# Kernel optimization log

Hardware: AMD Instinct MI355X
Metric: run time of the kernel (lower is better)

Reference implementation:

```python
import math
import jax, jax.numpy as jnp
from jax import lax

D_MODEL = 1024
BATCH = 8
SEQ = 2048
DEPTH = 2
DEC_BATCH = 32
DEC_SEQ = 4
PAST_LEN = 8192
PAGE_SIZE = 128

N_MIXERS = 2
N_NSA = (DEPTH + 1) // 2
N_GDN = DEPTH // 2
MEM_LEN = 256
HEAD_DIM = 64
NSA_HEADS = 12
NSA_KV_HEADS = 2
NSA_GROUP = NSA_HEADS // NSA_KV_HEADS
NSA_WIDTH = NSA_HEADS * HEAD_DIM
NSA_KV_COLS = NSA_KV_HEADS * HEAD_DIM
CMP_STRIDE = 16
CMP_BLOCK = 2 * CMP_STRIDE
CMP_HIDDEN = 128
SLC_BLOCK = 64
SLC_TOPN = 16
WINDOW = 512
SLC_QBLOCK = 64
WIN_QBLOCK = 128
GDN_HEADS = 6
GDN_DK = 128
GDN_DV = 128
GDN_WIDTH = GDN_HEADS * GDN_DV
GDN_CONV = 4
GDN_CONV_CH = 2 * GDN_HEADS * GDN_DK + GDN_HEADS * GDN_DV
GDN_CHUNK = 64
XA_HEADS = 4
XA_DIM = 64
XA_WIDTH = XA_HEADS * XA_DIM
MIX_WIDTH = NSA_WIDTH + XA_WIDTH
NSA_MIX_IN = NSA_WIDTH + 6 * NSA_KV_COLS + 3 * NSA_HEADS
NSA_IN = NSA_MIX_IN + XA_WIDTH
GDN_MIX_IN = GDN_CONV_CH + GDN_WIDTH + 2 * GDN_HEADS
GDN_IN = GDN_MIX_IN + XA_WIDTH
D_FF = 4 * D_MODEL
NORM_EPS = 1e-6
L2_EPS = 1e-6
NEG_INF = -1e30
FORCED = 1e9


def rms_norm(x, g):
    xf = x.astype(jnp.float32)
    y = xf * lax.rsqrt(jnp.mean(xf * xf, axis=-1, keepdims=True) + NORM_EPS)
    return (y * g.astype(jnp.float32)).astype(x.dtype)


def alibi_slopes():
    h = jnp.arange(1, NSA_HEADS + 1, dtype=jnp.float32)
    return jnp.exp2(-8.0 * h / NSA_HEADS).reshape(NSA_KV_HEADS, NSA_GROUP)


def masked_softmax(s, mask):
    return jax.nn.softmax(jnp.where(mask, s.astype(jnp.float32), NEG_INF), axis=-1)


def map_query_blocks(fn, T, qb, items):
    nb = -(-T // qb)
    pad = nb * qb - T
    split = []
    for a, ax in items:
        if pad:
            widths = [(0, 0)] * a.ndim
            widths[ax] = (0, pad)
            a = jnp.pad(a, widths, mode='edge')
        shp = a.shape
        a = a.reshape(shp[:ax] + (nb, qb) + shp[ax + 1:])
        split.append(jnp.moveaxis(a, ax, 0))
    out = jnp.moveaxis(lax.map(fn, tuple(split)), 0, 1)
    out = out.reshape((out.shape[0], nb * qb) + out.shape[3:])
    return out[:, :T]


def compress_blocks(kv, pe, w1, w2):
    B, L, KH, D = kv.shape
    c = kv.reshape(B, L // CMP_STRIDE, CMP_STRIDE, KH, D)
    blocks = jnp.concatenate([c[:, :-1], c[:, 1:]], axis=2) + pe[None, None, :, None, :]
    hid = jax.nn.silu(jnp.einsum('bnlkd,ldf->bnkf', blocks, w1))
    return jnp.einsum('bnkf,fd->bnkd', hid, w2)


def cmp_to_slc(nc, ns):
    start = jnp.arange(nc)[:, None] * CMP_STRIDE
    j = jnp.arange(ns)[None, :]
    return ((start < (j + 1) * SLC_BLOCK) & (start + CMP_BLOCK > j * SLC_BLOCK)).astype(jnp.float32)


def nsa_mix(q, pos, gates, kv_full, win_kv, win_pos0, pe_k, w1_k, w2_k, pe_v, w1_v, w2_v):
    B, T, H, D = q.shape
    L = kv_full.shape[1]
    dt = q.dtype
    f32 = jnp.float32
    slopes = alibi_slopes()
    qg = (q * D ** -0.5).reshape(B, T, NSA_KV_HEADS, NSA_GROUP, D)

    kc = compress_blocks(kv_full[:, :, 0], pe_k, w1_k, w2_k)
    vc = compress_blocks(kv_full[:, :, 1], pe_v, w1_v, w2_v)
    nc = kc.shape[1]
    cdist = pos[:, None] - (jnp.arange(nc) * CMP_STRIDE + CMP_BLOCK - 1)[None, :]
    cvis = cdist >= 0
    s = jnp.einsum('btkgd,bnkd->bkgtn', qg, kc).astype(f32) - slopes[:, :, None, None] * cdist.astype(f32)
    p_cmp = masked_softmax(s, cvis) * jnp.any(cvis, axis=-1, keepdims=True)
    o_cmp = jnp.einsum('bkgtn,bnkd->btkgd', p_cmp.astype(dt), vc)

    ns = L // SLC_BLOCK
    imp = jnp.einsum('bkgtn,nj->bktj', p_cmp, cmp_to_slc(nc, ns))
    blk = jnp.arange(ns)[None, :]
    cur = (pos // SLC_BLOCK)[:, None]
    forced = (blk == 0) | (blk == cur) | (blk == cur - 1)
    imp = jnp.where(forced, FORCED, jnp.where(blk <= cur, imp, NEG_INF))
    top_s, top_i = lax.top_k(imp, min(SLC_TOPN, ns))
    top_ok = top_s > 0.5 * NEG_INF

    kb = kv_full[:, :, 2].reshape(B, ns, SLC_BLOCK, NSA_KV_HEADS, D).transpose(0, 3, 1, 2, 4)
    vb = kv_full[:, :, 3].reshape(B, ns, SLC_BLOCK, NSA_KV_HEADS, D).transpose(0, 3, 1, 2, 4)
    gather = jax.vmap(jax.vmap(lambda blocks, idx: blocks[idx]))

    def slc_block(args):
        qb, pb, ib, okb = args
        ks = gather(kb, ib)
        vs = gather(vb, ib)
        kpos = ib[..., None] * SLC_BLOCK + jnp.arange(SLC_BLOCK)
        dist = pb[:, None, None] - kpos
        mask = ((dist >= 0) & okb[..., None])[:, :, None]
        sc = jnp.einsum('btkgd,bktnsd->bkgtns', qb, ks).astype(f32) - slopes[:, :, None, None, None] * dist[:, :, None].astype(f32)
        sh = sc.shape
        pr = masked_softmax(sc.reshape(sh[:4] + (-1,)), mask.reshape(mask.shape[:4] + (-1,)))
        return jnp.einsum('bkgtns,bktnsd->btkgd', pr.reshape(sh).astype(dt), vs)

    o_slc = map_query_blocks(slc_block, T, min(SLC_QBLOCK, T), [(qg, 1), (pos, 0), (top_i, 2), (top_ok, 2)])

    qw = min(WIN_QBLOCK, T)
    kvw = jnp.pad(win_kv, ((0, 0), (WINDOW, qw), (0, 0), (0, 0), (0, 0)))

    def win_block(args):
        qb, pb = args
        kv = lax.dynamic_slice_in_dim(kvw, pb[0] - win_pos0, WINDOW + qw, axis=1)
        kpos = pb[0] - WINDOW + jnp.arange(WINDOW + qw)
        dist = pb[:, None] - kpos[None, :]
        mask = (dist >= 0) & (dist < WINDOW) & (kpos >= win_pos0)[None, :]
        sc = jnp.einsum('btkgd,bskd->bkgts', qb, kv[:, :, 0]).astype(f32) - slopes[:, :, None, None] * dist.astype(f32)
        pr = masked_softmax(sc, mask)
        return jnp.einsum('bkgts,bskd->btkgd', pr.astype(dt), kv[:, :, 1])

    o_win = map_query_blocks(win_block, T, qw, [(qg, 1), (pos, 0)])

    g = gates.reshape(B, T, NSA_KV_HEADS, NSA_GROUP, 3)
    o = g[..., 0:1] * o_cmp + g[..., 1:2] * o_slc + g[..., 2:3] * o_win
    return o.reshape(B, T, H * D)


def nsa_layer_mix(proj, pos0, past, pe_k, w1_k, w2_k, pe_v, w1_v, w2_v):
    B, T, _ = proj.shape
    q = proj[..., :NSA_WIDTH].reshape(B, T, NSA_HEADS, HEAD_DIM)
    kv = proj[..., NSA_WIDTH:NSA_WIDTH + 6 * NSA_KV_COLS].reshape(B, T, 6, NSA_KV_HEADS, HEAD_DIM)
    gates = jax.nn.sigmoid(proj[..., NSA_WIDTH + 6 * NSA_KV_COLS:NSA_MIX_IN]).reshape(B, T, NSA_HEADS, 3)
    rows, win_new = kv[:, :, :4], kv[:, :, 4:]
    if past is None:
        full, win, win_pos0 = rows, win_new, pos0
    else:
        full = jnp.concatenate([past[0], rows], axis=1)
        win = jnp.concatenate([past[1], win_new], axis=1)
        win_pos0 = pos0 - past[1].shape[1]
    L = full.shape[1]
    Lp = -(-L // SLC_BLOCK) * SLC_BLOCK
    full = jnp.pad(full, ((0, 0), (0, Lp - L), (0, 0), (0, 0), (0, 0)))
    pos = pos0 + jnp.arange(T, dtype=jnp.int32)
    o = nsa_mix(q, pos, gates, full, win, win_pos0, pe_k, w1_k, w2_k, pe_v, w1_v, w2_v)
    return o, rows, win[:, -min(WINDOW, win.shape[1]):]


def chunked_gated_delta(q, k, v, g, beta, S0):
    B, T, H, DK = q.shape
    DV = v.shape[-1]
    f32 = jnp.float32
    C = min(GDN_CHUNK, T)
    nc = -(-T // C)
    pad = nc * C - T
    q = q.astype(f32)
    k = k.astype(f32)
    q = q * lax.rsqrt(jnp.sum(q * q, -1, keepdims=True) + L2_EPS) * DK ** -0.5
    k = k * lax.rsqrt(jnp.sum(k * k, -1, keepdims=True) + L2_EPS)

    def prep(a):
        a = a.astype(f32)
        a = jnp.pad(a, [(0, 0), (0, pad)] + [(0, 0)] * (a.ndim - 2))
        a = a.reshape((B, nc, C) + a.shape[2:])
        return jnp.moveaxis(jnp.moveaxis(a, 3, 2), 1, 0)

    q, k, v, g, beta = prep(q), prep(k), prep(v), prep(g), prep(beta)
    gc = jnp.cumsum(g, axis=-1)
    incl = jnp.tril(jnp.ones((C, C), bool))
    strict = jnp.tril(jnp.ones((C, C), bool), -1)
    decay = jnp.exp(jnp.where(incl, gc[..., :, None] - gc[..., None, :], NEG_INF))
    kb = k * beta[..., None]
    A = jnp.where(strict, jnp.einsum('nbhid,nbhjd->nbhij', kb, k) * decay, 0.0)
    rhs = jnp.concatenate([v * beta[..., None], kb * jnp.exp(gc)[..., None]], axis=-1)
    sol = lax.linalg.triangular_solve(A, rhs, left_side=True, lower=True, unit_diagonal=True)
    u, w = sol[..., :DV], sol[..., DV:]
    qk = jnp.where(incl, jnp.einsum('nbhid,nbhjd->nbhij', q, k) * decay, 0.0)

    def step(S, xs):
        qc, kc, uc, wc, gcc, qkc = xs
        v_new = uc - jnp.einsum('bhck,bhkv->bhcv', wc, S)
        o = jnp.einsum('bhck,bhkv->bhcv', qc * jnp.exp(gcc)[..., None], S) + jnp.einsum('bhij,bhjv->bhiv', qkc, v_new)
        gl = gcc[..., -1:]
        S = S * jnp.exp(gl)[..., None] + jnp.einsum('bhck,bhcv->bhkv', kc * jnp.exp(gl - gcc)[..., None], v_new)
        return S, o

    S, o = lax.scan(step, S0.astype(f32), (q, k, u, w, gc, qk))
    o = jnp.swapaxes(jnp.moveaxis(o, 0, 1), 2, 3).reshape(B, nc * C, H, DV)[:, :T]
    return o, S


def gdn_mix(proj, conv_buf, S0, conv_w, a_log, dt_bias, norm_g):
    B, T, _ = proj.shape
    f32 = jnp.float32
    qkv = proj[..., :GDN_CONV_CH]
    z = proj[..., GDN_CONV_CH:GDN_CONV_CH + GDN_WIDTH].reshape(B, T, GDN_HEADS, GDN_DV)
    b_raw = proj[..., GDN_CONV_CH + GDN_WIDTH:GDN_CONV_CH + GDN_WIDTH + GDN_HEADS]
# ... rest of the reference not shown
```

## Files before the change

kernel.hip:

```cpp
#include <hip/hip_runtime.h>
#include <hip/hip_cooperative_groups.h>
#include <cstdio>
#include <cstdint>
namespace cg = cooperative_groups;

typedef unsigned short bf16_t;
typedef short bf16x8 __attribute__((ext_vector_type(8)));
typedef float f32x4 __attribute__((ext_vector_type(4)));
typedef unsigned u32x4 __attribute__((ext_vector_type(4)));
typedef unsigned u32x2 __attribute__((ext_vector_type(2)));

constexpr int DM = 1024, NB = 8, SEQ = 2048, MP = NB * SEQ, DB = 32, DSEQ = 4, MS = DB * DSEQ, MT = MP + MS, MPAD = 16640;
constexpr int PAST = 8192, NPAGES = 64;
constexpr int NSA_IN = 1828, NSA_INP = 1920, GDN_IN = 3340, GDN_INP = 3456, DFF = 4096;
constexpr int MEMROWS = NB * 256;
constexpr int NT = 512;
constexpr float NEG_INF = -1e30f;

constexpr size_t O_Y = 0;
constexpr size_t O_NSAKV = 16908288;
constexpr size_t O_WINP = 25362432;
constexpr size_t O_WINS = 26411008;
constexpr size_t O_GSP = 30605312;
constexpr size_t O_GSS = 31391744;
// ... 1051 lines not shown
        }
        const int ne = br == 0 ? nun : 9;
#pragma unroll 1
        for (int e = w; e < ne; e += 8) {
            const float* kbase; int stride, nvalid, kpos0; bool on = true;
            if (br == 0) {
                const int ent = __builtin_amdgcn_readfirstlane(ulist[e]), j = ent & 0xff; on = ((ent >> (8 + t)) & 1) != 0; kpos0 = 64 * j; stride = 512;
                if (j < 128) { kbase = p.in[3] + ((size_t)pt[b * NPAGES + (j >> 1)] * 128 + (j & 1) * 64) * 512 + 256 + kvh * 64; nvalid = 64; }
                else { kbase = nsakv + ((size_t)MP + b * 4) * 512 + 256 + kvh * 64; nvalid = 4; }
            } else {
                stride = 256; kpos0 = PAST - 512 + 64 * e;
                if (e < 8) { kbase = p.in[4] + ((size_t)(b * 512 + 64 * e)) * 256 + kvh * 64; nvalid = 64; }
                else { kbase = (const float*)(p.ws + WS_WKV) + ((size_t)MP + b * 4) * 256 + kvh * 64; nvalid = 4; }
            }
            bf16x8 kf[4][2];
            s_load_k(kbase, stride, nvalid, kf, fr, fq);
            s_stage_v(kbase + 128, stride, nvalid, vt, lane);
            f32x4 s[2][4];
            s_qk(kf, qf, s);
            const int dist0 = qpos - kpos0 - 4 * fq;
#pragma unroll
            for (int mi = 0; mi < 2; ++mi)
#pragma unroll
                for (int kt = 0; kt < 4; ++kt)
#pragma unroll
                    for (int r = 0; r < 4; ++r) {
                        const int dist = dist0 - 16 * kt - r;
                        const bool ok = on && dist >= 0 && dist < (br == 0 ? 0x7fffffff : 512);
                        s[mi][kt][r] = ok ? s[mi][kt][r] - slope2[mi] * (float)dist : -INFINITY;
                    }
            f_softmax_step<2>(s, o, m, l);
            bf16x8 pf[2][2];
            f_cvt<2>(s, pf);
            f_pvf<2>(vt, pf, o, fr, fq);
            WSYNC();
        }
        __syncthreads();
#pragma unroll
        for (int mi = 0; mi < 2; ++mi) {
            float ls = l[mi]; ls += __shfl_xor(ls, 16); ls += __shfl_xor(ls, 32);
            if (fq == 0) { stat[(w * 32 + 16 * mi + fr) * 2] = m[mi]; stat[(w * 32 + 16 * mi + fr) * 2 + 1] = ls; }
#pragma unroll
            for (int dt = 0; dt < 4; ++dt) *(f32x4*)(part + ((size_t)(w * 32 + 16 * mi + fr)) * 64 + 16 * dt + 4 * fq) = o[mi][dt];
        }
        __syncthreads();
#pragma unroll
        for (int i = 0; i < 3; ++i) {
            const int idx = tid + 512 * i, row = idx >> 6, d = idx & 63;
            const int g = row < 16 ? (row >> 2) : 4 + ((row - 16) >> 2), tt = row & 3;
            float M = -1e30f;
#pragma unroll
            for (int ww = 0; ww < 8; ++ww) M = fmaxf(M, stat[(ww * 32 + row) * 2]);
            float L = 0.f, a = 0.f;
#pragma unroll
            for (int ww = 0; ww < 8; ++ww) { const float sc = fexp2(stat[(ww * 32 + row) * 2] - M); L += stat[(ww * 32 + row) * 2 + 1] * sc; a += part[(ww * 32 + row) * 64 + d] * sc; }
            outacc[i] += (a / L) * gates[((size_t)MP + b * 4 + tt) * 36 + (kvh * 6 + g) * 3 + 1 + br];
        }
        __syncthreads();
    }
#pragma unroll
    for (int i = 0; i < 3; ++i) {
        const int idx = tid + 512 * i, row = idx >> 6, d = idx & 63;
        const int g = row < 16 ? (row >> 2) : 4 + ((row - 16) >> 2), tt = row & 3;
        omix[((size_t)MP + b * 4 + tt) * DM + (kvh * 6 + g) * 64 + d] = (bf16_t)f2bf(outacc[i]);
    }
}

__device__ __forceinline__ void xattn_flash_item(const Prm& p, int b, int hd, int tb, int layer, unsigned char* smem) {
    int tid = threadIdx.x; asm volatile("" : "+v"(tid));
    const int lane = tid & 63, w = tid >> 6, fr = lane & 15, fq = lane >> 4;
    const bf16_t* XQB = (const bf16_t*)(p.ws + WS_XQB);
    const bf16_t* kbase = (const bf16_t*)(p.ws + WS_MEMKVB) + (size_t)(b * 2 + layer) * 256 * 512 + hd * 64;
    const bf16_t* vbase = kbase + 256;
    bf16_t* omix = (bf16_t*)(p.ws + WS_OMIX);
    const size_t tok0 = (size_t)b * SEQ + 256 * tb + 32 * w;
    bf16x8 qf[2][2];
#pragma unroll
    for (int mi = 0; mi < 2; ++mi)
#pragma unroll
        for (int ks = 0; ks < 2; ++ks) qf[mi][ks] = *(const bf16x8*)(XQB + (tok0 + 16 * mi + fr) * 256 + hd * 64 + ks * 32 + fq * 8);
    f32x4 o[2][4]; float m[2], l[2];
#pragma unroll
    for (int mi = 0; mi < 2; ++mi) {
        m[mi] = -1e30f; l[mi] = 0.f;
#pragma unroll
        for (int dt = 0; dt < 4; ++dt) o[mi][dt] = (f32x4){0.f, 0.f, 0.f, 0.f};
    }
    u32x4 rk, rv; unsigned koff, voff; f_offs(tid, 512, koff, voff);
    f_load(kbase, vbase, koff, voff, rk, rv);
    int buf = 0;
#pragma unroll 1
    for (int kb = 0; kb < 4; ++kb) {
        f_store(smem, buf, rk, rv, tid);
        __syncthreads();
        if (kb < 3) f_load(kbase + (size_t)(kb + 1) * 64 * 512, vbase + (size_t)(kb + 1) * 64 * 512, koff, voff, rk, rv);
        f32x4 s[2][4];
        f_qk<2>(f_sk(smem, buf), qf, s, fr, fq);
        f_softmax_step<2>(s, o, m, l);
        f_pv<2>(f_sv(smem, buf), s, o, fr, fq);
        buf ^= 1;
    }
#pragma unroll
    for (int mi = 0; mi < 2; ++mi) {
        float ls = l[mi]; ls += __shfl_xor(ls, 16); ls += __shfl_xor(ls, 32);
        const float inv = 1.f / ls;
#pragma unroll
        for (int dt = 0; dt < 4; ++dt) {
            const f32x4 v = o[mi][dt] * inv; u32x2 wv; wv.x = pk2(v.x, v.y); wv.y = pk2(v.z, v.w);
            *(u32x2*)(omix + (tok0 + 16 * mi + fr) * DM + 768 + hd * 64 + 16 * dt + 4 * fq) = wv;
        }
    }
    __syncthreads();
}

constexpr int C_RHS = 0;
constexpr int C_WT = 0, C_UT = 18432;
constexpr int C_AM = 65536;
constexpr int C_KB = 81920;
constexpr int C_QB = 99328;
constexpr int C_KT = 116736;
constexpr int C_QK = 135168;
constexpr int C_SC = 144384;
static_assert(C_SC + 1024 <= LDS_BYTES, "gdn chunk lds");
typedef const bf16x8* cfragp;
__device__ __forceinline__ bf16x8 ldf(const bf16_t* base, int row, int ld, int k) { return *(const bf16x8*)(base + row * ld + k); }

__device__ __forceinline__ void gdn_chunk_item(const Prm& p, int b, int h, int c, unsigned char* smem) {
    int tid = threadIdx.x; asm volatile("" : "+v"(tid));
    const int lane = tid & 63, w = __builtin_amdgcn_readfirstlane(tid >> 6), fr = lane & 15, fq = lane >> 4;
    float* RHS = (float*)(smem + C_RHS); float* AM = (float*)(smem + C_AM);
    bf16_t* KB = (bf16_t*)(smem + C_KB); bf16_t* QB_ = (bf16_t*)(smem + C_QB); bf16_t* KT = (bf16_t*)(smem + C_KT); bf16_t* QK = (bf16_t*)(smem + C_QK);
    bf16_t* WT = (bf16_t*)(smem + C_WT); bf16_t* UT = (bf16_t*)(smem + C_UT);
    float* sgc = (float*)(smem + C_SC); float* sbeta = sgc + 64; float* segc = sgc + 128; float* sekt = sgc + 192;
    const float* raw = (const float*)(p.ws + WS_QKVRAW);
    const float* cw = p.in[20];
    const int cid = (b * 6 + h) * 32 + c;
    const size_t tok0 = (size_t)b * SEQ + 64 * c;
    unsigned char* chk = p.ws + WS_CHK + (size_t)cid * CHK_BYTES;
    if (w == 0) {
        const float* ba = (const float*)(p.ws + WS_BA) + (tok0 + lane) * 12;
        const float bt = sigmoidf_(ba[h]);
        const float xx = ba[6 + h] + p.in[22][h];
        const float sp = fmaxf(xx, 0.f) + log1pf(expf(-fabsf(xx)));
        float g = -expf(p.in[21][h]) * sp;
#pragma unroll
        for (int off = 1; off < 64; off <<= 1) { const float v = __shfl_up(g, off); if (lane >= off) g += v; }
        const float gl = __shfl(g, 63);
        sgc[lane] = g; sbeta[lane] = bt; segc[lane] = expf(g); sekt[lane] = expf(gl - g);
        if (lane == 0) ((float*)(p.ws + WS_EGL))[cid] = expf(gl);
    }
    __syncthreads();
    {
        float act[3][2][8];
#pragma unroll
        for (int gi = 0; gi < 3; ++gi)
#pragma unroll
            for (int u = 0; u < 2; ++u) {
                const int col = gi * 768 + h * 128 + 64 * u + lane;
                const float w0 = cw[col], w1 = cw[2304 + col], w2 = cw[2 * 2304 + col], w3 = cw[3 * 2304 + col];
                const int t0 = 64 * c + 8 * w;
                const float* rp = raw + ((size_t)b * SEQ + t0) * 2304 + col;
                float x0 = t0 >= 3 ? rp[-3 * 2304] : 0.f, x1 = t0 >= 2 ? rp[-2 * 2304] : 0.f, x2 = t0 >= 1 ? rp[-2304] : 0.f;
#pragma unroll
                for (int i = 0; i < 8; ++i) {
                    const float x3 = rp[i * 2304];
                    const float a = w0 * x0 + w1 * x1 + w2 * x2 + w3 * x3;
                    act[gi][u][i] = siluf_(a);
                    x0 = x1; x1 = x2; x2 = x3;
                    if (t0 + i >= SEQ - 3) p.out[O_GCP + ((size_t)(b * 3 + (t0 + i - (SEQ - 3)))) * 2304 + col] = x3;
                }
            }
#pragma unroll
        for (int i = 0; i < 8; ++i) {
            const int tt = 8 * w + i;
            const float sq = wave_sum(act[0][0][i] * act[0][0][i] + act[0][1][i] * act[0][1][i]);
            const float sk = wave_sum(act[1][0][i] * act[1][0][i] + act[1][1][i] * act[1][1][i]);
            const float rq = rsqrtf(sq + 1e-6f) * 0.08838834764831845f, rk = rsqrtf(sk + 1e-6f);
            const float bt = sbeta[tt], eg = segc[tt], ek = sekt[tt];
#pragma unroll
            for (int u = 0; u < 2; ++u) {
                const int d = 64 * u + lane;
                const float qn = act[0][u][i] * rq, kn = act[1][u][i] * rk, vv = act[2][u][i];
                QB_[tt * 136 + d] = (bf16_t)f2bf(qn);
                KB[tt * 136 + d] = (bf16_t)f2bf(kn);
                KT[d * 72 + tt] = (bf16_t)f2bf(kn * ek);
                RHS[tt * 256 + d] = vv * bt;
                RHS[tt * 256 + 128 + d] = kn * bt * eg;
            }
        }
    }
    __syncthreads();
    {
        const int it = w & 3; const bool isqk = w >= 4;
        const bf16_t* Ab = isqk ? QB_ : KB;
        bf16x8 af[4];
#pragma unroll
        for (int ks = 0; ks < 4; ++ks) af[ks] = ldf(Ab, 16 * it + fr, 136, 32 * ks + 8 * fq);
#pragma unroll
        for (int jt = 0; jt < 4; ++jt) {
            f32x4 acc = (f32x4){0.f, 0.f, 0.f, 0.f};
            if (jt <= it) {
#pragma unroll
                for (int ks = 0; ks < 4; ++ks) acc = __builtin_amdgcn_mfma_f32_16x16x32_bf16(af[ks], ldf(KB, 16 * jt + fr, 136, 32 * ks + 8 * fq), acc, 0, 0, 0);
            }
            const int j = 16 * jt + fr; const float gj = sgc[j];
#pragma unroll
            for (int r = 0; r < 4; ++r) {
                const int i = 16 * it + 4 * fq + r;
                const float dec = expf(fminf(sgc[i] - gj, 0.f));
                if (!isqk) AM[j * 64 + i] = (j < i) ? sbeta[i] * acc[r] * dec : 0.f;
                else QK[i * 72 + j] = (bf16_t)f2bf((j <= i) ? acc[r] * dec : 0.f);
            }
        }
    }
    __syncthreads();
    if (tid < 256) {
#pragma unroll 1
        for (int blk = 0; blk < 4; ++blk) {
            float xb[16];
#pragma unroll
            for (int ii = 0; ii < 16; ++ii) xb[ii] = RHS[(16 * blk + ii) * 256 + tid];
#pragma unroll 1
            for (int j = 0; j < 16 * blk; ++j) {
                const float xj = RHS[j * 256 + tid];
                const float* ar = AM + j * 64 + 16 * blk;
#pragma unroll
                for (int i4 = 0; i4 < 4; ++i4) { const f32x4 av = *(const f32x4*)(ar + 4 * i4); xb[4 * i4] -= av.x * xj; xb[4 * i4 + 1] -= av.y * xj; xb[4 * i4 + 2] -= av.z * xj; xb[4 * i4 + 3] -= av.w * xj; }
            }
#pragma unroll
            for (int jj = 0; jj < 15; ++jj) {
                const float* ar = AM + (16 * blk + jj) * 64 + 16 * blk;
#pragma unroll
                for (int ii = jj + 1; ii < 16; ++ii) xb[ii] -= ar[ii] * xb[jj];
            }
#pragma unroll
            for (int ii = 0; ii < 16; ++ii) RHS[(16 * blk + ii) * 256 + tid] = xb[ii];
        }
    }
    {
        float x[64];
        if (tid < 256) {
#pragma unroll
            for (int i = 0; i < 64; ++i) x[i] = RHS[i * 256 + tid];
        }
        __syncthreads();
        if (tid < 256) {
            bf16_t* dst = (tid < 128) ? UT + tid * 72 : WT + (tid - 128) * 72;
#pragma unroll
            for (int i8 = 0; i8 < 8; ++i8) {
                u32x4 wv; wv.x = pk2(x[8 * i8], x[8 * i8 + 1]); wv.y = pk2(x[8 * i8 + 2], x[8 * i8 + 3]); wv.z = pk2(x[8 * i8 + 4], x[8 * i8 + 5]); wv.w = pk2(x[8 * i8 + 6], x[8 * i8 + 7]);
                *(u32x4*)(dst + 8 * i8) = wv;
            }
        }
    }
    __syncthreads();
    {
        bf16_t* Mf = (bf16_t*)chk; bf16_t* Qf = (bf16_t*)(chk + 32768); bf16_t* Nf = (bf16_t*)(chk + 49152); bf16_t* Of = (bf16_t*)(chk + 81920);
        {
            const bf16x8 b0 = ldf(KT, 16 * w + fr, 72, 8 * fq), b1 = ldf(KT, 16 * w + fr, 72, 32 + 8 * fq);
#pragma unroll
            for (int bt = 0; bt < 8; ++bt) {
                f32x4 acc = __builtin_amdgcn_mfma_f32_16x16x32_bf16(ldf(WT, 16 * bt + fr, 72, 8 * fq), b0, (f32x4){0.f, 0.f, 0.f, 0.f}, 0, 0, 0);
                acc = __builtin_amdgcn_mfma_f32_16x16x32_bf16(ldf(WT, 16 * bt + fr, 72, 32 + 8 * fq), b1, acc, 0, 0, 0);
                u32x2 wv; wv.x = pk2(-acc.x, -acc.y); wv.y = pk2(-acc.z, -acc.w);
                *(u32x2*)(Mf + ((size_t)((w * 4 + (bt >> 1)) * 64 + lane)) * 8 + 4 * (bt & 1)) = wv;
            }
        }
        {
            const bf16x8 b0 = ldf(UT, 16 * w + fr, 72, 8 * fq), b1 = ldf(UT, 16 * w + fr, 72, 32 + 8 * fq);
#pragma unroll
            for (int at = 0; at < 8; ++at) {
                f32x4 acc = __builtin_amdgcn_mfma_f32_16x16x32_bf16(ldf(KT, 16 * at + fr, 72, 8 * fq), b0, (f32x4){0.f, 0.f, 0.f, 0.f}, 0, 0, 0);
                acc = __builtin_amdgcn_mfma_f32_16x16x32_bf16(ldf(KT, 16 * at + fr, 72, 32 + 8 * fq), b1, acc, 0, 0, 0);
                u32x2 wv; wv.x = pk2(acc.x, acc.y); wv.y = pk2(acc.z, acc.w);
                *(u32x2*)(Nf + ((size_t)((w * 8 + at) * 64 + lane)) * 4) = wv;
            }
#pragma unroll
            for (int it = 0; it < 4; ++it) {
                f32x4 acc = __builtin_amdgcn_mfma_f32_16x16x32_bf16(ldf(QK, 16 * it + fr, 72, 8 * fq), b0, (f32x4){0.f, 0.f, 0.f, 0.f}, 0, 0, 0);
                acc = __builtin_amdgcn_mfma_f32_16x16x32_bf16(ldf(QK, 16 * it + fr, 72, 32 + 8 * fq), b1, acc, 0, 0, 0);
                u32x2 wv; wv.x = pk2(acc.x, acc.y); wv.y = pk2(acc.z, acc.w);
                *(u32x2*)(Of + ((size_t)((w * 4 + it) * 64 + lane)) * 4) = wv;
            }
        }
        {
            const int it = w & 3;
            const bf16x8 b0 = ldf(QK, 16 * it + fr, 72, 8 * fq), b1 = ldf(QK, 16 * it + fr, 72, 32 + 8 * fq);
            const int i = 16 * it + fr; const float eg = segc[i];
#pragma unroll
            for (int a4 = 0; a4 < 4; ++a4) {
                const int at = 4 * (w >> 2) + a4;
                f32x4 acc = __builtin_amdgcn_mfma_f32_16x16x32_bf16(ldf(WT, 16 * at + fr, 72, 8 * fq), b0, (f32x4){0.f, 0.f, 0.f, 0.f}, 0, 0, 0);
                acc = __builtin_amdgcn_mfma_f32_16x16x32_bf16(ldf(WT, 16 * at + fr, 72, 32 + 8 * fq), b1, acc, 0, 0, 0);
                const u32x2 qv = *(const u32x2*)(QB_ + i * 136 + 16 * at + 4 * fq);
                const float q0 = __builtin_bit_cast(float, qv.x << 16), q1 = __builtin_bit_cast(float, qv.x & 0xffff0000u), q2 = __builtin_bit_cast(float, qv.y << 16), q3 = __builtin_bit_cast(float, qv.y & 0xffff0000u);
                u32x2 wv; wv.x = pk2(q0 * eg - acc.x, q1 * eg - acc.y); wv.y = pk2(q2 * eg - acc.z, q3 * eg - acc.w);
                *(u32x2*)(Qf + ((size_t)((it * 4 + (at >> 1)) * 64 + lane)) * 8 + 4 * (at & 1)) = wv;
            }
        }
    }
    __syncthreads();
}

__device__ __forceinline__ void gdn_scan_item(const Prm& p, int b, int h, unsigned char* smem) {
    int tid = threadIdx.x; asm volatile("" : "+v"(tid));
    const int lane = tid & 63, w = __builtin_amdgcn_readfirstlane(tid >> 6), fr = lane & 15, fq = lane >> 4;
    const int cid0 = (b * 6 + h) * 32;
    const unsigned char* chk0 = p.ws + WS_CHK + (size_t)cid0 * CHK_BYTES;
    const float* egl = (const float*)(p.ws + WS_EGL) + cid0;
    float* go = (float*)(p.ws + WS_GO);
    const size_t tok0 = (size_t)b * SEQ;
    f32x4 S[8];
#pragma unroll
    for (int at = 0; at < 8; ++at) S[at] = (f32x4){0.f, 0.f, 0.f, 0.f};
    u32x4 st[6];
#pragma unroll
    for (int i = 0; i < 6; ++i) st[i] = *(const u32x4*)(chk0 + (size_t)(tid + 512 * i) * 16);
#pragma unroll 1
    for (int c = 0; c < 32; ++c) {
        unsigned char* buf = smem + (c & 1) * 49152;
#pragma unroll
        for (int i = 0; i < 6; ++i) *(u32x4*)(buf + (size_t)(tid + 512 * i) * 16) = st[i];
        __syncthreads();
        const unsigned char* chk = chk0 + (size_t)c * CHK_BYTES;
        if (c + 1 < 32) {
#pragma unroll
            for (int i = 0; i < 6; ++i) st[i] = *(const u32x4*)(chk + CHK_BYTES + (size_t)(tid + 512 * i) * 16);
        }
        u32x2 nf[8], of[4];
#pragma unroll
        for (int at = 0; at < 8; ++at) nf[at] = *(const u32x2*)(chk + 49152 + ((size_t)((w * 8 + at) * 64 + lane)) * 8);
#pragma unroll
        for (int it = 0; it < 4; ++it) of[it] = *(const u32x2*)(chk + 81920 + ((size_t)((w * 4 + it) * 64 + lane)) * 8);
        const float eg = egl[c];
        bf16x8 sf[4];
#pragma unroll
        for (int ks = 0; ks < 4; ++ks) {
            u32x4 wv; wv.x = pk2(S[2 * ks].x, S[2 * ks].y); wv.y = pk2(S[2 * ks].z, S[2 * ks].w); wv.z = pk2(S[2 * ks + 1].x, S[2 * ks + 1].y); wv.w = pk2(S[2 * ks + 1].z, S[2 * ks + 1].w);
            sf[ks] = __builtin_bit_cast(bf16x8, wv);
        }
        const bf16x8* mfr = (const bf16x8*)buf + lane;
        const bf16x8* qfr = (const bf16x8*)(buf + 32768) + lane;
#pragma unroll
        for (int it = 0; it < 4; ++it) {
            f32x4 acc;
            acc.x = __builtin_bit_cast(float, of[it].x << 16); acc.y = __builtin_bit_cast(float, of[it].x & 0xffff0000u);
            acc.z = __builtin_bit_cast(float, of[it].y << 16); acc.w = __builtin_bit_cast(float, of[it].y & 0xffff0000u);
#pragma unroll
            for (int ks = 0; ks < 4; ++ks) acc = __builtin_amdgcn_mfma_f32_16x16x32_bf16(qfr[64 * (it * 4 + ks)], sf[ks], acc, 0, 0, 0);
            float* gp = go + (tok0 + 64 * c + 16 * it + 4 * fq) * 768 + h * 128 + 16 * w + fr;
            gp[0] = acc.x; gp[768] = acc.y; gp[2 * 768] = acc.z; gp[3 * 768] = acc.w;
        }
#pragma unroll
        for (int at = 0; at < 8; ++at) {
            f32x4 acc;
            acc.x = S[at].x * eg + __builtin_bit_cast(float, nf[at].x << 16); acc.y = S[at].y * eg + __builtin_bit_cast(float, nf[at].x & 0xffff0000u);
            acc.z = S[at].z * eg + __builtin_bit_cast(float, nf[at].y << 16); acc.w = S[at].w * eg + __builtin_bit_cast(float, nf[at].y & 0xffff0000u);
#pragma unroll
            for (int ks = 0; ks < 4; ++ks) acc = __builtin_amdgcn_mfma_f32_16x16x32_bf16(mfr[64 * (at * 4 + ks)], sf[ks], acc, 0, 0, 0);
            S[at] = acc;
        }
    }
    float* sout = p.out + O_GSP + ((size_t)(b * 6 + h)) * 16384;
#pragma unroll
    for (int at = 0; at < 8; ++at)
#pragma unroll
        for (int r = 0; r < 4; ++r) sout[(16 * at + 4 * fq + r) * 128 + 16 * w + fr] = S[at][r];
    __threadfence();
    __syncthreads();
    const float* z = (const float*)(p.ws + WS_Z);
    const float* ng = p.in[23];
    bf16_t* omix = (bf16_t*)(p.ws + WS_OMIX);
    for (int tt = w; tt < SEQ; tt += 8) {
        const size_t tok = tok0 + tt;
        const float o0 = __builtin_nontemporal_load(go + tok * 768 + h * 128 + lane), o1 = __builtin_nontemporal_load(go + tok * 768 + h * 128 + 64 + lane);
        const float ss = wave_sum(o0 * o0 + o1 * o1);
        const float rs = rsqrtf(ss * (1.f / 128.f) + 1e-6f);
        const float z0 = z[tok * 768 + h * 128 + lane], z1 = z[tok * 768 + h * 128 + 64 + lane];
        omix[tok * DM + h * 128 + lane] = (bf16_t)f2bf(o0 * rs * ng[lane] * siluf_(z0));
        omix[tok * DM + h * 128 + 64 + lane] = (bf16_t)f2bf(o1 * rs * ng[64 + lane] * siluf_(z1));
    }
    __syncthreads();
}

__global__ void __launch_bounds__(NT) mega(Prm p) {
    extern __shared__ __attribute__((aligned(16))) unsigned char smem[];
    cg::grid_group grid = cg::this_grid();
    const int G = gridDim.x, NGW = G * 8;
#define PHASE_PRO \
    int tid = threadIdx.x; asm volatile("" : "+v"(tid)); \
    const int lane = tid & 63, wid = tid >> 6, gw = blockIdx.x * 8 + wid; (void)lane; (void)gw; \
    unsigned char* ws = p.ws; asm volatile("" : "+s"(ws)); \
    float* rowss = (float*)(ws + WS_ROWSS); float* rowss_mem = rowss + 5 * MPAD; (void)rowss_mem; \
    bf16_t* xg = (bf16_t*)(ws + WS_XG); bf16_t* omix = (bf16_t*)(ws + WS_OMIX); float* X = (float*)(ws + WS_X); bf16_t* hid = (bf16_t*)(ws + WS_HID); \
    (void)xg; (void)omix; (void)X; (void)hid;
#ifndef PH_MASK
#define PH_MASK 0x7fff
#endif
#define IN(k) (((PH_MASK >> (k)) & 1) && p.ph_lo <= (k) && (k) < p.ph_hi)
#define SYNC(k) do { if (IN(k) && IN((k) + 1)) grid.sync(); } while (0)

    if (IN(0)) {
        PHASE_PRO
        float* scr = (float*)smem + wid * (64 * 33);
        int base = 0;
#define TR(Wp, K_, N_, Np_, dst_) do { const int nblk = (Np_) / 32, items = ((K_) / 64) * nblk; int first = gw - (base % NGW); if (first < 0) first += NGW; \
        for (int it = first; it < items; it += NGW) transpose_item((Wp), (K_), (N_), (bf16_t*)(ws + (dst_)), scr, it, nblk, lane); base += items; } while (0)
        TR(p.in[12], DM, NSA_IN, NSA_INP, WS_WT_NSA);
        TR(p.in[19], DM, GDN_IN, GDN_INP, WS_WT_GDN);
        TR(p.in[24], DM, DM, DM, WS_WT_OUT);
        TR(p.in[24] + (size_t)DM * DM, DM, DM, DM, WS_WT_OUT + (size_t)DM * DM * 2);
        TR(p.in[26], DM, DFF, DFF, WS_WT_UP);
        TR(p.in[26] + (size_t)DM * DFF, DM, DFF, DFF, WS_WT_UP + (size_t)DM * DFF * 2);
        TR(p.in[27], DFF, DM, DM, WS_WT_DOWN);
        TR(p.in[27] + (size_t)DM * DFF, DFF, DM, DM, WS_WT_DOWN + (size_t)DM * DFF * 2);
        TR(p.in[11], DM, 512, 512, WS_WT_MEM);
        TR(p.in[11] + (size_t)DM * 512, DM, 512, 512, WS_WT_MEM + (size_t)DM * 512 * 2);
        TR(p.in[14], 2048, 128, 128, WS_WT_C1);
        TR(p.in[17], 2048, 128, 128, WS_WT_C1 + (size_t)2048 * 128 * 2);
#undef TR
        for (int r = gw; r < MT; r += NGW) {
            const float* xr = r < MP ? p.in[0] + (size_t)r * DM : p.in[1] + (size_t)(r - MP) * DM;
            const float s = row_scale_bf16(xr, p.in[9], xg + (size_t)r * DM, lane);
            if (lane == 0) { rowss[r] = s; rowss[MPAD + r] = 0.f; rowss[2 * MPAD + r] = 0.f; rowss[3 * MPAD + r] = 0.f; rowss[4 * MPAD + r] = 0.f; }
        }
        for (int r = gw; r < MEMROWS; r += NGW) {
            const float* xr = p.in[2] + (size_t)r * DM;
            const float s = row_scale_bf16(xr, p.in[10], (bf16_t*)(ws + WS_MEMG) + (size_t)r * DM, lane);
            (void)row_scale_bf16(xr, p.in[10] + DM, (bf16_t*)(ws + WS_MEMG) + (size_t)(MEMROWS + r) * DM, lane);
            if (lane == 0) rowss_mem[r] = s;
        }
        for (int it = gw; it < 256; it += NGW) {
            const int j = it >> 7, f = it & 127;
            const float* pe = p.in[j ? 16 : 13]; const float* w1 = p.in[j ? 17 : 14];
            float s = 0.f;
            for (int k = lane; k < 2048; k += 64) s += pe[k] * w1[(size_t)k * 128 + f];
            s = wave_sum(s);
            if (lane == 0) ((float*)(ws + WS_CBIAS))[it] = s;
        }
        {
            const f32x4* src = (const f32x4*)p.in[4]; f32x4* dst = (f32x4*)(p.out + O_WINS);
            const int total = DB * 508 * 64;
            for (int i = blockIdx.x * NT + tid; i < total; i += G * NT) { const int b = i / (508 * 64), r = i % (508 * 64); dst[(size_t)b * 512 * 64 + r] = src[(size_t)b * 512 * 64 + 4 * 64 + r]; }
        }
    }
    SYNC(0);

    if (IN(1)) {
        PHASE_PRO
        constexpr int T_IN = 65 * 15, T_MEM = 2 * 8 * 4, T_CS = 2 * 128;
        for (int t = blockIdx.x; t < T_IN + T_MEM + T_CS; t += G) {
            if (t < T_IN) {
                ALPlain al{xg, DM};
                EpiNsaIn ep{rowss, (float*)(ws + WS_Q0), p.out + O_NSAKV, (float*)(ws + WS_WKV), (float*)(ws + WS_GATES), (float*)(ws + WS_XQ), p.out + O_WINP, p.out + O_WINS, (bf16_t*)(ws + WS_QB), (bf16_t*)(ws + WS_KVB), (bf16_t*)(ws + WS_XQB)};
                gemm_tile(smem, al, (const bf16_t*)(ws + WS_WT_NSA), DM, t / 15, t % 15, ep);
            } else if (t < T_IN + T_MEM) {
                const int u = t - T_IN, layer = u >> 5, r = u & 31;
                ALPlain al{(const bf16_t*)(ws + WS_MEMG) + (size_t)layer * MEMROWS * DM, DM};
                EpiMem ep{rowss_mem, p.out + O_MEMKV, layer, (bf16_t*)(ws + WS_MEMKVB)};
                gemm_tile(smem, al, (const bf16_t*)(ws + WS_WT_MEM) + (size_t)layer * 512 * DM, DM, r >> 2, r & 3, ep);
            } else {
                const int u = t - T_IN - T_MEM, j = u >> 7, tm = u & 127;
                ALCmp al{p.in[3], (const int*)p.in[8], j, 1};
                EpiCmp1 ep{(const float*)(ws + WS_CBIAS) + j * 128, (float*)(ws + WS_CHID) + ((size_t)j * CROWS + CROWS_P) * 128};
                gemm_tile(smem, al, (const bf16_t*)(ws + WS_WT_C1) + (size_t)j * 128 * 2048, 2048, tm, 0, ep);
            }
        }
    }
    SYNC(1);

    if (IN(2)) {
        PHASE_PRO
        for (int t = blockIdx.x; t < 16; t += G) {
            const int j = t >> 3, tm = t & 7;
            ALCmp al{p.out + O_NSAKV, nullptr, j, 0};
            EpiCmp1 ep{(const float*)(ws + WS_CBIAS) + j * 128, (float*)(ws + WS_CHID) + ((size_t)j * CROWS) * 128};
            gemm_tile(smem, al, (const bf16_t*)(ws + WS_WT_C1) + (size_t)j * 128 * 2048, 2048, tm, 0, ep);
        }
        __syncthreads();
        for (int it = blockIdx.x; it < 256; it += G) xattn_flash_item(p, it >> 5, (it >> 3) & 3, it & 7, 0, smem);
        __syncthreads();
        float* wl = (float*)smem + wid * 320;
        for (int tok = MP + gw; tok < MT; tok += NGW) xattn_item(p, tok, 0, wl, lane);
    }
    SYNC(2);

    if (IN(3)) {
        PHASE_PRO
        for (int r = gw; r < 2 * CROWS; r += NGW) {
            const int j = r / CROWS;
            const float* hrow = (const float*)(ws + WS_CHID) + (size_t)r * 128;
            const float* w2 = p.in[j ? 18 : 15];
            float o = 0.f;
            for (int f = 0; f < 128; ++f) o += hrow[f] * w2[f * 64 + lane];
            ((float*)(ws + WS_KC))[(size_t)r * 64 + lane] = o;
            const int rr = r % CROWS;
            if (rr < CROWS_P) ((bf16_t*)(ws + WS_KCB))[((size_t)j * CROWS_P + rr) * 64 + lane] = (bf16_t)f2bf(o);
        }
    }
    SYNC(3);

    if (IN(4)) {
        PHASE_PRO
        for (int rd = 0; rd * G < 512; ++rd) {
            const int k = (rd & 1) ? (rd + 1) * G - 1 - (int)blockIdx.x : rd * G + (int)blockIdx.x;
            if (k < 0 || k >= 512) continue;
            nsa_flash_item(p, (k & 15) >> 1, k & 1, 31 - (k >> 4), smem);
        }
        __syncthreads();
        for (int it = blockIdx.x; it < 64; it += G) nsa_sample_item(p, it >> 1, it & 1, smem);
    }
    SYNC(4);

    if (IN(5)) {
        PHASE_PRO
        for (int t = blockIdx.x; t < 65 * 8; t += G) {
            ALPlain al{omix, DM};
            EpiRes ep{p.in[0], p.in[1], X, xg, p.in[25], rowss + MPAD};
            gemm_tile(smem, al, (const bf16_t*)(ws + WS_WT_OUT), DM, t >> 3, t & 7, ep);
        }
    }
    SYNC(5);
    if (IN(6)) {
        PHASE_PRO
        for (int t = blockIdx.x; t < 65 * 32; t += G) {
            ALPlain al{xg, DM};
            EpiUp ep{rowss + MPAD, hid};
            gemm_tile(smem, al, (const bf16_t*)(ws + WS_WT_UP), DM, t >> 5, t & 31, ep);
        }
    }
    SYNC(6);
    if (IN(7)) {
        PHASE_PRO
        for (int t = blockIdx.x; t < 65 * 8; t += G) {
            ALPlain al{hid, DFF};
            EpiRes ep{X, X + (size_t)MP * DM, X, xg, p.in[9] + DM, rowss + 2 * MPAD};
            gemm_tile(smem, al, (const bf16_t*)(ws + WS_WT_DOWN), DFF, t >> 3, t & 7, ep);
        }
    }
    SYNC(7);
    if (IN(8)) {
        PHASE_PRO
        for (int t = blockIdx.x; t < 65 * 27; t += G) {
            ALPlain al{xg, DM};
            EpiGdnIn ep{rowss + 2 * MPAD, (float*)(ws + WS_QKVRAW), (float*)(ws + WS_Z), (float*)(ws + WS_BA), (float*)(ws + WS_XQ), (bf16_t*)(ws + WS_XQB)};
            gemm_tile(smem, al, (const bf16_t*)(ws + WS_WT_GDN), DM, t / 27, t % 27, ep);
        }
    }
    SYNC(8);
    if (IN(9)) {
        PHASE_PRO
        for (int tok = MP + gw; tok < MT; tok += NGW) gdn_prep_item(p, tok, lane);
        __syncthreads();
        for (int it = blockIdx.x; it < 1536; it += G) gdn_chunk_item(p, it / 192, (it / 32) % 6, it % 32, smem);
        __syncthreads();
        for (int it = blockIdx.x; it < 256; it += G) xattn_flash_item(p, it >> 5, (it >> 3) & 3, it & 7, 1, smem);
        __syncthreads();
        float* wl = (float*)smem + wid * 320;
        for (int tok = MP + gw; tok < MT; tok += NGW) xattn_item(p, tok, 1, wl, lane);
    }
    SYNC(9);
    if (IN(10)) {
        PHASE_PRO
        for (int it = blockIdx.x; it < 48 + 192; it += G) { if (it < 48) gdn_scan_item(p, it / 6, it % 6, smem); else gdn_rec_item(p, it, smem); }
    }
    SYNC(10);
    if (IN(11)) {
        PHASE_PRO
        for (int t = blockIdx.x; t < 65 * 8; t += G) {
            ALPlain al{omix, DM};
            EpiRes ep{X, X + (size_t)MP * DM, X, xg, p.in[25] + DM, rowss + 3 * MPAD};
            gemm_tile(smem, al, (const bf16_t*)(ws + WS_WT_OUT) + (size_t)DM * DM, DM, t >> 3, t & 7, ep);
        }
    }
    SYNC(11);
    if (IN(12)) {
        PHASE_PRO
        for (int t = blockIdx.x; t < 65 * 32; t += G) {
            ALPlain al{xg, DM};
            EpiUp ep{rowss + 3 * MPAD, hid};
            gemm_tile(smem, al, (const bf16_t*)(ws + WS_WT_UP) + (size_t)DM * DFF, DM, t >> 5, t & 31, ep);
        }
    }
    SYNC(12);
    if (IN(13)) {
        PHASE_PRO
        for (int t = blockIdx.x; t < 65 * 8; t += G) {
            ALPlain al{hid, DFF};
            EpiRes ep{X, X + (size_t)MP * DM, X, xg, nullptr, rowss + 4 * MPAD};
            gemm_tile(smem, al, (const bf16_t*)(ws + WS_WT_DOWN) + (size_t)DM * DFF, DFF, t >> 3, t & 7, ep);
        }
    }
    SYNC(13);
    if (IN(14)) {
        PHASE_PRO
        const float* gf = p.in[28];
        for (int r = gw; r < MT; r += NGW) {
            const f32x4* xr = (const f32x4*)(X + (size_t)r * DM);
            f32x4 v[4]; float s = 0.f;
#pragma unroll
            for (int j = 0; j < 4; ++j) { v[j] = xr[lane + 64 * j]; s += v[j].x * v[j].x + v[j].y * v[j].y + v[j].z * v[j].z + v[j].w * v[j].w; }
            s = wave_sum(s);
            const float rs = rsqrtf(s * (1.f / DM) + 1e-6f);
            f32x4* yo = (f32x4*)(p.out + O_Y + (size_t)r * DM);
#pragma unroll
            for (int j = 0; j < 4; ++j) { const f32x4 gv = *((const f32x4*)gf + lane + 64 * j); yo[lane + 64 * j] = v[j] * rs * gv; }
        }
    }
#undef IN
#undef SYNC
}

constexpr int N_PHASES = 15;

extern "C" void kernel_launch(void* const* d_in, const int* in_sizes, int n_in, void* d_out, int out_size, void* d_ws, size_t ws_size, hipStream_t stream) {
    static int grid = 0;
    if (grid == 0) {
        int dev = 0, cus = 0, per_cu = 0;
        if (n_in != 29 || ws_size < WS_END) { fprintf(stderr, "kernel_launch: unexpected n_in %d / ws %zu (need %zu)\n", n_in, ws_size, (size_t)WS_END); grid = -1; return; }
        hipGetDevice(&dev);
        hipDeviceGetAttribute(&cus, hipDeviceAttributeMultiprocessorCount, dev);
        if (hipFuncSetAttribute((const void*)mega, hipFuncAttributeMaxDynamicSharedMemorySize, LDS_BYTES) != hipSuccess) { fprintf(stderr, "hipFuncSetAttribute failed\n"); grid = -1; return; }
        hipOccupancyMaxActiveBlocksPerMultiprocessor(&per_cu, (const void*)mega, NT, LDS_BYTES);
        if (per_cu < 1) { fprintf(stderr, "occupancy query returned %d\n", per_cu); grid = -1; return; }
        if (per_cu > 2) per_cu = 2;
        grid = cus * per_cu;
        fprintf(stderr, "kernel_launch: grid %d (%d per CU)\n", grid, per_cu);
    }
    if (grid < 0) return;
    Prm p{};
    for (int i = 0; i < 29; ++i) p.in[i] = (const float*)d_in[i];
    p.out = (float*)d_out; p.ws = (unsigned char*)d_ws; p.ph_lo = 0; p.ph_hi = N_PHASES;
    void* args[] = {&p};
    hipError_t e = hipLaunchCooperativeKernel((const void*)mega, dim3(grid), dim3(NT), args, LDS_BYTES, stream);
    if (e != hipSuccess) fprintf(stderr, "cooperative launch failed: %s (grid %d)\n", hipGetErrorString(e), grid);
}
```

Baseline: 3.868 ms.

## Fuse GDN output RMSNorm and gating into the chunk scan loop

The scan loop no longer writes per-chunk outputs to a global fp32 buffer and re-reads them in a separate normalization pass. Each wave now reduces squared outputs across lanes into a double-buffered LDS partial-sum array, and one iteration later finishes the RMSNorm, gate and SiLU(z) and writes bf16 output directly. This removes a global fp32 write/read round trip and a threadfence, and overlaps the epilogue with the next chunk. In exchange it adds shuffles, extra LDS traffic, a 33rd loop iteration and strided z loads inside the critical scan loop.

```diff
diff --git a/kernel.hip b/kernel.hip
--- a/kernel.hip
+++ b/kernel.hip
@@ -1377,26 +1377,51 @@
     __syncthreads();
 }
 
+constexpr int SC_PART = 98304;
+static_assert(SC_PART + 4096 <= LDS_BYTES, "scan lds");
 __device__ __forceinline__ void gdn_scan_item(const Prm& p, int b, int h, unsigned char* smem) {
     int tid = threadIdx.x; asm volatile("" : "+v"(tid));
     const int lane = tid & 63, w = __builtin_amdgcn_readfirstlane(tid >> 6), fr = lane & 15, fq = lane >> 4;
     const int cid0 = (b * 6 + h) * 32;
     const unsigned char* chk0 = p.ws + WS_CHK + (size_t)cid0 * CHK_BYTES;
     const float* egl = (const float*)(p.ws + WS_EGL) + cid0;
-    float* go = (float*)(p.ws + WS_GO);
+    const float* z = (const float*)(p.ws + WS_Z);
+    bf16_t* omix = (bf16_t*)(p.ws + WS_OMIX);
+    const float ngv = p.in[23][16 * w + fr];
     const size_t tok0 = (size_t)b * SEQ;
+    float* part = (float*)(smem + SC_PART);
     f32x4 S[8];
 #pragma unroll
     for (int at = 0; at < 8; ++at) S[at] = (f32x4){0.f, 0.f, 0.f, 0.f};
     u32x4 st[6];
 #pragma unroll
     for (int i = 0; i < 6; ++i) st[i] = *(const u32x4*)(chk0 + (size_t)(tid + 512 * i) * 16);
+    f32x4 oprev[4], zprev[4];
+#pragma unroll
+    for (int it = 0; it < 4; ++it) { oprev[it] = (f32x4){0.f, 0.f, 0.f, 0.f}; zprev[it] = (f32x4){0.f, 0.f, 0.f, 0.f}; }
 #pragma unroll 1
-    for (int c = 0; c < 32; ++c) {
-        unsigned char* buf = smem + (c & 1) * 49152;
-#pragma unroll
-        for (int i = 0; i < 6; ++i) *(u32x4*)(buf + (size_t)(tid + 512 * i) * 16) = st[i];
-        __syncthreads();
+    for (int c = 0; c <= 32; ++c) {
+        if (c < 32) {
+            unsigned char* buf = smem + (c & 1) * 49152;
+#pragma unroll
+            for (int i = 0; i < 6; ++i) *(u32x4*)(buf + (size_t)(tid + 512 * i) * 16) = st[i];
+        }
+        __syncthreads();
+        if (c > 0) {
+            const float* pp = part + ((c - 1) & 1) * 512;
+#pragma unroll
+            for (int it = 0; it < 4; ++it)
+#pragma unroll
+                for (int r = 0; r < 4; ++r) {
+                    const int i = 16 * it + 4 * fq + r;
+                    const f32x4 p0 = *(const f32x4*)(pp + i * 8), p1 = *(const f32x4*)(pp + i * 8 + 4);
+                    const float ss = ((p0.x + p0.y) + (p0.z + p0.w)) + ((p1.x + p1.y) + (p1.z + p1.w));
+                    const float rs = rsqrtf(ss * (1.f / 128.f) + 1e-6f);
+                    omix[(tok0 + 64 * (c - 1) + i) * DM + h * 128 + 16 * w + fr] = (bf16_t)f2bf(oprev[it][r] * rs * ngv * siluf_(zprev[it][r]));
+                }
+        }
+        if (c == 32) break;
+        const unsigned char* buf = smem + (c & 1) * 49152;
         const unsigned char* chk = chk0 + (size_t)c * CHK_BYTES;
         if (c + 1 < 32) {
 #pragma unroll
@@ -1407,6 +1432,10 @@
         for (int at = 0; at < 8; ++at) nf[at] = *(const u32x2*)(chk + 49152 + ((size_t)((w * 8 + at) * 64 + lane)) * 8);
 #pragma unroll
         for (int it = 0; it < 4; ++it) of[it] = *(const u32x2*)(chk + 81920 + ((size_t)((w * 4 + it) * 64 + lane)) * 8);
+#pragma unroll
+        for (int it = 0; it < 4; ++it)
+#pragma unroll
+            for (int r = 0; r < 4; ++r) zprev[it][r] = z[(tok0 + 64 * c + 16 * it + 4 * fq + r) * 768 + h * 128 + 16 * w + fr];
         const float eg = egl[c];
         bf16x8 sf[4];
 #pragma unroll
@@ -1416,6 +1445,7 @@
         }
         const bf16x8* mfr = (const bf16x8*)buf + lane;
         const bf16x8* qfr = (const bf16x8*)(buf + 32768) + lane;
+        float* pw = part + (c & 1) * 512;
 #pragma unroll
         for (int it = 0; it < 4; ++it) {
             f32x4 acc;
@@ -1423,8 +1453,13 @@
             acc.z = __builtin_bit_cast(float, of[it].y << 16); acc.w = __builtin_bit_cast(float, of[it].y & 0xffff0000u);
 #pragma unroll
             for (int ks = 0; ks < 4; ++ks) acc = __builtin_amdgcn_mfma_f32_16x16x32_bf16(qfr[64 * (it * 4 + ks)], sf[ks], acc, 0, 0, 0);
-            float* gp = go + (tok0 + 64 * c + 16 * it + 4 * fq) * 768 + h * 128 + 16 * w + fr;
-            gp[0] = acc.x; gp[768] = acc.y; gp[2 * 768] = acc.z; gp[3 * 768] = acc.w;
+            oprev[it] = acc;
+#pragma unroll
+            for (int r = 0; r < 4; ++r) {
+                float q2 = acc[r] * acc[r];
+                q2 += __shfl_xor(q2, 1); q2 += __shfl_xor(q2, 2); q2 += __shfl_xor(q2, 4); q2 += __shfl_xor(q2, 8);
+                if (fr == 0) pw[(16 * it + 4 * fq + r) * 8 + w] = q2;
+            }
         }
 #pragma unroll
         for (int at = 0; at < 8; ++at) {
@@ -1441,20 +1476,6 @@
     for (int at = 0; at < 8; ++at)
 #pragma unroll
         for (int r = 0; r < 4; ++r) sout[(16 * at + 4 * fq + r) * 128 + 16 * w + fr] = S[at][r];
-    __threadfence();
-    __syncthreads();
-    const float* z = (const float*)(p.ws + WS_Z);
-    const float* ng = p.in[23];
-    bf16_t* omix = (bf16_t*)(p.ws + WS_OMIX);
-    for (int tt = w; tt < SEQ; tt += 8) {
-        const size_t tok = tok0 + tt;
-        const float o0 = __builtin_nontemporal_load(go + tok * 768 + h * 128 + lane), o1 = __builtin_nontemporal_load(go + tok * 768 + h * 128 + 64 + lane);
-        const float ss = wave_sum(o0 * o0 + o1 * o1);
-        const float rs = rsqrtf(ss * (1.f / 128.f) + 1e-6f);
-        const float z0 = z[tok * 768 + h * 128 + lane], z1 = z[tok * 768 + h * 128 + 64 + lane];
-        omix[tok * DM + h * 128 + lane] = (bf16_t)f2bf(o0 * rs * ng[lane] * siluf_(z0));
-        omix[tok * DM + h * 128 + 64 + lane] = (bf16_t)f2bf(o1 * rs * ng[64 + lane] * siluf_(z1));
-    }
     __syncthreads();
 }
 
```

Result: faster. 3.789 ms (-2.0%).
